# Performance work log

Hardware: AMD Instinct MI355X
Metric: run time of the kernel (lower is better)

## Reference

```python
"""One inference step of a hybrid streaming encoder trunk (DEPTH layers), two request groups sharing weights.

Per layer (pre-RMSNorm, plain residual adds):
  h = x + Mixer(RMSNorm(x));  x' = h + SwiGLU(RMSNorm(h));  final RMSNorm after the stack.
Mixer = parallel branches merged Griffin-style:
  z = xn @ w_in (one combined projection) -> [pool input p | q | k | v | forget logits | branch gate logits]
  branch A: multi-scale trailing-window pooling (windows 2,4,8,16 on 4 channel groups, cumulative-sum form,
            mean minus token, per-group linear map, per-channel scale), lifted to D_MODEL by w_branch_pool
  branch B: forgetting attention (FoX), logit[t,s] += sum_{s<j<=t} log f_j, per-frame causal, no positional
            encoding; prompt group swept in 128-query blocks; lifted to D_MODEL by w_branch_attn
  merged = sigmoid(gA) * A + sigmoid(gB) * B, then one output projection w_out.

Inputs:
  x_prompt   (BATCH, SEQ, D_MODEL)            first SEQ frames of BATCH new streams (positions 0..SEQ-1)
  x_sample   (DEC_BATCH, DEC_SEQ, D_MODEL)    next frames of DEC_BATCH running streams (positions PAST_LEN..)
  cache_k    (DEPTH, DEC_BATCH, PAST_LEN, FOX_HEADS, HEAD_DIM)
  cache_v    (DEPTH, DEC_BATCH, PAST_LEN, FOX_HEADS, HEAD_DIM)
  cache_logf (DEPTH, DEC_BATCH, PAST_LEN, FOX_HEADS)      log forget value per cached row and head
  state_pool (DEPTH, DEC_BATCH, POOL_STATE, POOL_WIDTH)   last 15 pooling-input rows
  weights (leading DEPTH axis except norm_final)
Returns tuple:
  (y_prompt (BATCH, SEQ, D_MODEL), y_sample (DEC_BATCH, DEC_SEQ, D_MODEL),
   k_prompt (DEPTH, BATCH, SEQ, FOX_HEADS, HEAD_DIM), v_prompt (same), logf_prompt (DEPTH, BATCH, SEQ, FOX_HEADS),
   pool_prompt (DEPTH, BATCH, POOL_STATE, POOL_WIDTH),
   k_sample (DEPTH, DEC_BATCH, DEC_SEQ, FOX_HEADS, HEAD_DIM), v_sample (same),
   logf_sample (DEPTH, DEC_BATCH, DEC_SEQ, FOX_HEADS), pool_sample (DEPTH, DEC_BATCH, POOL_STATE, POOL_WIDTH))
"""
import jax, jax.numpy as jnp
from jax import lax

D_MODEL = 1024
BATCH = 1
SEQ = 16384
DEPTH = 1
DEC_BATCH = 32
DEC_SEQ = 32
PAST_LEN = 1024

POOL_WIDTH = 512
POOL_WINDOWS = (2, 4, 8, 16)
POOL_GROUPS = len(POOL_WINDOWS)
POOL_GROUP_DIM = POOL_WIDTH // POOL_GROUPS
POOL_STATE = max(POOL_WINDOWS) - 1
FOX_HEADS = 8
HEAD_DIM = 64
FOX_WIDTH = FOX_HEADS * HEAD_DIM
N_BRANCHES = 2
D_IN = POOL_WIDTH + 3 * FOX_WIDTH + FOX_HEADS + N_BRANCHES * D_MODEL
D_FF = -(-8 * D_MODEL // (3 * 256)) * 256
Q_BLOCK = 128
EPS = 1e-6
NEG_INF = -1e30


def rmsnorm(x, g):
    xf = x.astype(jnp.float32)
    y = xf * lax.rsqrt(jnp.mean(xf * xf, axis=-1, keepdims=True) + EPS)
    return (y * g.astype(jnp.float32)).astype(x.dtype)


def project_in(xn, w_in):
    z = xn @ w_in
    b, t = z.shape[0], z.shape[1]
    idx = [POOL_WIDTH, POOL_WIDTH + FOX_WIDTH, POOL_WIDTH + 2 * FOX_WIDTH,
           POOL_WIDTH + 3 * FOX_WIDTH, POOL_WIDTH + 3 * FOX_WIDTH + FOX_HEADS]
    p, q, k, v, fl, gl = jnp.split(z, idx, axis=-1)
    q = q.reshape(b, t, FOX_HEADS, HEAD_DIM)
    k = k.reshape(b, t, FOX_HEADS, HEAD_DIM)
    v = v.reshape(b, t, FOX_HEADS, HEAD_DIM)
    return p, q, k, v, fl, gl


def pool_mixer(p_ext, pos0, w_group, pool_scale):
    """p_ext: (B, POOL_STATE + T, POOL_WIDTH), history rows then current rows; current row t is at position pos0 + t."""
    b = p_ext.shape[0]
    t = p_ext.shape[1] - POOL_STATE
    pf = p_ext.astype(jnp.float32)
    cs = jnp.cumsum(pf, axis=1)
    cs = jnp.concatenate([jnp.zeros_like(cs[:, :1]), cs], axis=1)
    end = cs[:, POOL_STATE + 1:]
    pos = pos0 + jnp.arange(t)
    outs = []
    for g, w in enumerate(POOL_WINDOWS):
        lo, hi = g * POOL_GROUP_DIM, (g + 1) * POOL_GROUP_DIM
        start = cs[:, POOL_STATE + 1 - w: POOL_STATE + 1 - w + t, lo:hi]
        cnt = jnp.minimum(w, pos + 1).astype(jnp.float32)[None, :, None]
        outs.append((end[..., lo:hi] - start) / cnt)
    pooled = jnp.concatenate(outs, axis=-1)
    d = (pooled - pf[:, POOL_STATE:]).reshape(b, t, POOL_GROUPS, POOL_GROUP_DIM)
    mixed = jnp.einsum('btgc,gcd->btgd', d, w_group.astype(jnp.float32)).reshape(b, t, POOL_WIDTH)
    return (mixed * pool_scale.astype(jnp.float32)).astype(p_ext.dtype)


def fox_attend(q, k, v, cq, ck, qpos, kpos):
    """q (B,Q,H,Dh), k/v (B,K,H,Dh), cq (B,Q,H), ck (B,K,H) cumulative log-forget; per-frame causal."""
    logits = jnp.einsum('bqhd,bkhd->bhqk', q, k).astype(jnp.float32) * (HEAD_DIM ** -0.5)
    bias = jnp.transpose(cq, (0, 2, 1))[..., :, None] - jnp.transpose(ck, (0, 2, 1))[..., None, :]
    mask = kpos[None, :] <= qpos[:, None]
    logits = jnp.where(mask, logits + bias, NEG_INF)
    probs = jax.nn.softmax(logits, axis=-1)
    return jnp.einsum('bhqk,bkhd->bqhd', probs.astype(v.dtype), v)


def fox_prompt(q, k, v, logf):
    b, s = q.shape[0], q.shape[1]
    c = jnp.cumsum(logf.astype(jnp.float32), axis=1)
    kpos = jnp.arange(s)

    def block(i):
        s0 = i * Q_BLOCK
        qb = lax.dynamic_slice_in_dim(q, s0, Q_BLOCK, axis=1)
        cq = lax.dynamic_slice_in_dim(c, s0, Q_BLOCK, axis=1)
        qpos = s0 + jnp.arange(Q_BLOCK)
        return fox_attend(qb, k, v, cq, c, qpos, kpos)

    out = lax.map(block, jnp.arange(s // Q_BLOCK))
    return jnp.transpose(out, (1, 0, 2, 3, 4)).reshape(b, s, FOX_HEADS, HEAD_DIM)


def fox_sample(q, k, v, logf, cache_k, cache_v, cache_logf):
    past = cache_k.shape[1]
    t = q.shape[1]
    k_all = jnp.concatenate([cache_k.astype(k.dtype), k], axis=1)
    v_all = jnp.concatenate([cache_v.astype(v.dtype), v], axis=1)
    logf_all = jnp.concatenate([cache_logf.astype(jnp.float32), logf.astype(jnp.float32)], axis=1)
    c = jnp.cumsum(logf_all, axis=1)
    qpos = past + jnp.arange(t)
    kpos = jnp.arange(past + t)
    return fox_attend(q, k_all, v_all, c[:, past:], c, qpos, kpos)


def merge_branches(o_pool, o_attn, gate_logits, w_branch_pool, w_branch_attn, b_gate, w_out):
    g = jax.nn.sigmoid(gate_logits + b_gate)
    g_pool, g_attn = jnp.split(g, N_BRANCHES, axis=-1)
    b, t = o_attn.shape[0], o_attn.shape[1]
    merged = g_pool * (o_pool @ w_branch_pool) + g_attn * (o_attn.reshape(b, t, FOX_WIDTH) @ w_branch_attn)
    return merged @ w_out


def swiglu(x, w_gate, w_up, w_down):
    return (jax.nn.silu(x @ w_gate) * (x @ w_up)) @ w_down


def setup_inputs(seed: int = 0) -> dict:
    key = jax.random.key(seed)
    ks = jax.random.split(key, 24)
    f32 = jnp.float32
    nrm = lambda k, shape, scale: jax.random.normal(k, shape, f32) * scale
    return {
        "x_prompt": nrm(ks[0], (BATCH, SEQ, D_MODEL), 1.0),
        "x_sample": nrm(ks[1], (DEC_BATCH, DEC_SEQ, D_MODEL), 1.0),
        "cache_k": nrm(ks[2], (DEPTH, DEC_BATCH, PAST_LEN, FOX_HEADS, HEAD_DIM), 1.0),
        "cache_v": nrm(ks[3], (DEPTH, DEC_BATCH, PAST_LEN, FOX_HEADS, HEAD_DIM), 1.0),
        "cache_logf": jax.nn.log_sigmoid(2.0 + nrm(ks[4], (DEPTH, DEC_BATCH, PAST_LEN, FOX_HEADS), 1.0)),
        "state_pool": nrm(ks[5], (DEPTH, DEC_BATCH, POOL_STATE, POOL_WIDTH), 1.0),
        "norm_mix": 1.0 + nrm(ks[6], (DEPTH, D_MODEL), 0.02),
        "w_in": nrm(ks[7], (DEPTH, D_MODEL, D_IN), D_MODEL ** -0.5),
        "b_forget": 2.0 + nrm(ks[8], (DEPTH, FOX_HEADS), 0.1),
        "w_pool_group": nrm(ks[9], (DEPTH, POOL_GROUPS, POOL_GROUP_DIM, POOL_GROUP_DIM), POOL_GROUP_DIM ** -0.5),
        "pool_scale": 1.0 + nrm(ks[10], (DEPTH, POOL_WIDTH), 0.1),
        "w_branch_pool": nrm(ks[11], (DEPTH, POOL_WIDTH, D_MODEL), POOL_WIDTH ** -0.5),
        "w_branch_attn": nrm(ks[12], (DEPTH, FOX_WIDTH, D_MODEL), FOX_WIDTH ** -0.5),
        "b_gate": nrm(ks[13], (DEPTH, N_BRANCHES * D_MODEL), 0.02),
        "w_out": nrm(ks[14], (DEPTH, D_MODEL, D_MODEL), D_MODEL ** -0.5),
        "norm_ffn": 1.0 + nrm(ks[15], (DEPTH, D_MODEL), 0.02),
        "w_ffn_gate": nrm(ks[16], (DEPTH, D_MODEL, D_FF), D_MODEL ** -0.5),
        "w_ffn_up": nrm(ks[17], (DEPTH, D_MODEL, D_FF), D_MODEL ** -0.5),
        "w_ffn_down": nrm(ks[18], (DEPTH, D_FF, D_MODEL), D_FF ** -0.5),
        "norm_final": 1.0 + nrm(ks[19], (D_MODEL,), 0.02),
    }


def reference(x_prompt, x_sample, cache_k, cache_v, cache_logf, state_pool, norm_mix, w_in, b_forget,
              w_pool_group, pool_scale, w_branch_pool, w_branch_attn, b_gate, w_out, norm_ffn,
              w_ffn_gate, w_ffn_up, w_ffn_down, norm_final):
    xp, xs = x_prompt, x_sample
    kp_l, vp_l, fp_l, pp_l, ks_l, vs_l, fs_l, ps_l = [], [], [], [], [], [], [], []
    for l in range(DEPTH):
        xn = rmsnorm(xp, norm_mix[l])
        p, q, k, v, fl, gl = project_in(xn, w_in[l])
        logf = jax.nn.log_sigmoid((fl + b_forget[l]).astype(jnp.float32))
        p_ext = jnp.concatenate([jnp.zeros((p.shape[0], POOL_STATE, POOL_WIDTH), p.dtype), p], axis=1)
        o_pool = pool_mixer(p_ext, 0, w_pool_group[l], pool_scale[l])
        o_attn = fox_prompt(q, k, v, logf)
        xp = xp + merge_branches(o_pool, o_attn, gl, w_branch_pool[l], w_branch_attn[l], b_gate[l], w_out[l])
        xp = xp + swiglu(rmsnorm(xp, norm_ffn[l]), w_ffn_gate[l], w_ffn_up[l], w_ffn_down[l])
        kp_l.append(k)
        vp_l.append(v)
        fp_l.append(logf)
        pp_l.append(p_ext[:, -POOL_STATE:])

        past = cache_k.shape[2]
        xn = rmsnorm(xs, norm_mix[l])
        p, q, k, v, fl, gl = project_in(xn, w_in[l])
        logf = jax.nn.log_sigmoid((fl + b_forget[l]).astype(jnp.float32))
        p_ext = jnp.concatenate([state_pool[l].astype(p.dtype), p], axis=1)
        o_pool = pool_mixer(p_ext, past, w_pool_group[l], pool_scale[l])
        o_attn = fox_sample(q, k, v, logf, cache_k[l], cache_v[l], cache_logf[l])
        xs = xs + merge_branches(o_pool, o_attn, gl, w_branch_pool[l], w_branch_attn[l], b_gate[l], w_out[l])
        xs = xs + swiglu(rmsnorm(xs, norm_ffn[l]), w_ffn_gate[l], w_ffn_up[l], w_ffn_down[l])
        ks_l.append(k)
        vs_l.append(v)
        fs_l.append(logf)
        ps_l.append(p_ext[:, -POOL_STATE:])

    y_prompt = rmsnorm(xp, norm_final)
    y_sample = rmsnorm(xs, norm_final)
    return (y_prompt, y_sample,
            jnp.stack(kp_l), jnp.stack(vp_l), jnp.stack(fp_l), jnp.stack(pp_l),
            jnp.stack(ks_l), jnp.stack(vs_l), jnp.stack(fs_l), jnp.stack(ps_l))
```

## Files before the change

### kernel.hip

```cpp
#include <hip/hip_runtime.h>
#include <hip/hip_cooperative_groups.h>
#include <cstdio>
#include <cstdint>
namespace cg = cooperative_groups;

#define LAS __attribute__((address_space(3)))
typedef unsigned short bf16_t;
typedef short bf16x8 __attribute__((ext_vector_type(8)));
typedef float f32x4 __attribute__((ext_vector_type(4)));
typedef float f32x2 __attribute__((ext_vector_type(2)));
typedef float f32x16 __attribute__((ext_vector_type(16)));
typedef unsigned u32x4 __attribute__((ext_vector_type(4)));
typedef unsigned u32x2 __attribute__((ext_vector_type(2)));
typedef __bf16 bf16x2_t __attribute__((ext_vector_type(2)));

constexpr int DM = 1024, SEQ = 16384, NSAMP = 1024, MROWS = SEQ + NSAMP;
constexpr int PAST = 1024, NH = 8, DIN = 4104, DFF = 2816;
constexpr float EPS = 1e-6f, LOG2E = 1.4426950408889634f, C2 = 0.125f * 1.4426950408889634f;
constexpr size_t O_Y = 0, O_KP = 17825792, O_VP = 26214400, O_LFP = 34603008, O_POOLP = 34734080, O_KS = 34741760, O_VS = 35266048,
                 O_LFS = 35790336, O_POOLS = 35798528;
constexpr size_t MiB = 1u << 20;
constexpr size_t WS_CTL = 0;
constexpr size_t CTL_HNQ = 0, CTL_HNK = 16384, CTL_RSS1 = 32768, CTL_RSS2 = 32768 + 81920, CTL_CTR = 32768 + 2 * 81920, CTL_ZERO_END = CTL_CTR + 256;
constexpr size_t WS_BAR = 208 * 1024;
// ... 492 lines not shown
    asm volatile("s_waitcnt lgkmcnt(0)" ::: "memory");
#pragma unroll
    for (int g = 0; g < 4; ++g) {
        const f32x4 a = *(const LAS f32x4*)(wsf + 8 * g + 4 * hi);
#pragma unroll
        for (int e = 0; e < 4; ++e) {
            bf16_t* o = orow0 + (size_t)(8 * g + 4 * hi + e) * 512 + ql;
            o[0] = cvt1(st.o0[4 * g + e] * a[e]); o[32] = cvt1(st.o1[4 * g + e] * a[e]);
        }
    }
    asm volatile("s_waitcnt lgkmcnt(0)" ::: "memory");
}

__device__ __forceinline__ void attn_prompt_item(int q0, int h, const bf16_t* Qb, const bf16_t* Kb, const bf16_t* Vt, const float* LH2, const float* TT2,
                                                 const float* hnQ, const float* hnK, bf16_t* OA, LAS float* wsf, int lane) {
    const int ql = lane & 31, hi = lane >> 5;
    const int jd = q0 >> 6, qoff = q0 & 63;
    bf16x8 qr[4];
    { const bf16_t* qp = Qb + (size_t)(q0 + ql) * 512 + h * 64 + 8 * hi;
#pragma unroll
      for (int d0 = 0; d0 < 4; ++d0) qr[d0] = *(const bf16x8*)(qp + 16 * d0); }
    const float* lh = LH2 + (size_t)h * SEQ;
    const float cq = lh[q0 + ql];
    float nb;
    { const int t128 = q0 >> 7;
      const float qa = sqrtf(hnQ[(t128 * 8 + h) * 2]), qb = sqrtf(hnQ[(t128 * 8 + h) * 2 + 1]);
      const float kda = sqrtf(hnK[(t128 * 8 + h) * 2]), kdb = sqrtf(hnK[(t128 * 8 + h) * 2 + 1]);
      float ka = fmaxf(hnK[(lane * 8 + h) * 2], hnK[((lane + 64) * 8 + h) * 2]), kb = fmaxf(hnK[(lane * 8 + h) * 2 + 1], hnK[((lane + 64) * 8 + h) * 2 + 1]);
      ka = sqrtf(wave_max(ka)); kb = sqrtf(wave_max(kb));
      nb = 1.02f * (qa * (ka + kda) + qb * (kb + kdb)) + 2.0f; }
    const float l2q0 = __shfl(cq, 0);
    AttnSt st; st.m = -INFINITY; st.l = 0.f;
#pragma unroll
    for (int r = 0; r < 16; ++r) { st.o0[r] = 0.f; st.o1[r] = 0.f; }
    float sub = 0.f;
    for (int j = jd; j >= 0; --j) {
        const bool diag = (j == jd);
        if (!diag) {
            if (nb + l2q0 + sub < -152.f) break;
            sub += TT2[j * 8 + h];
        }
        bf16x8 kf[8], vf[8];
        const bf16_t* kb = Kb + (size_t)(64 * j + ql) * 512 + h * 64 + 8 * hi;
#pragma unroll
        for (int half = 0; half < 2; ++half)
#pragma unroll
            for (int d0 = 0; d0 < 4; ++d0) kf[half * 4 + d0] = *(const bf16x8*)(kb + (size_t)half * 32 * 512 + 16 * d0);
        const bf16_t* vb = Vt + ((size_t)(h * 256 + j) * 64 + ql) * 64 + 8 * hi;
#pragma unroll
        for (int dh = 0; dh < 2; ++dh)
#pragma unroll
            for (int ks = 0; ks < 4; ++ks) vf[dh * 4 + ks] = *(const bf16x8*)(vb + dh * 32 * 64 + 16 * ks);
        const float cqs = cq + sub;
        f32x16 p0, p1;
#pragma unroll
        for (int g = 0; g < 4; ++g) {
            const f32x4 c0 = *(const f32x4*)(lh + 64 * j + 8 * g + 4 * hi), c1 = *(const f32x4*)(lh + 64 * j + 32 + 8 * g + 4 * hi);
#pragma unroll
            for (int e = 0; e < 4; ++e) {
                float b0 = cqs - c0[e], b1 = cqs - c1[e];
                if (diag) { const int kv = 8 * g + 4 * hi + e; if (kv > qoff + ql) b0 = -INFINITY; if (kv + 32 > qoff + ql) b1 = -INFINITY; }
                p0[4 * g + e] = b0; p1[4 * g + e] = b1;
            }
        }
        attn_step<false>(st, qr, kf, vf, p0, p1, wsf, ql, hi);
    }
    attn_finish(st, OA + (size_t)q0 * 512 + h * 64, wsf, ql, hi);
}

__device__ __forceinline__ bf16x8 ldk_f32(const float* p) { const f32x4 a = *(const f32x4*)p, b = *(const f32x4*)(p + 4); return __builtin_bit_cast(bf16x8, pack8(a, b)); }
__device__ __forceinline__ bf16x8 ldv_f32(const float* p) {
    u32x4 w; w.x = cvtpk(p[0], p[512]); w.y = cvtpk(p[1024], p[1536]); w.z = cvtpk(p[8 * 512], p[9 * 512]); w.w = cvtpk(p[10 * 512], p[11 * 512]);
    return __builtin_bit_cast(bf16x8, w);
}
__device__ __forceinline__ void attn_sample_item(int b, int h, const bf16_t* Qb, const float* ck, const float* cv, const float* clf, const float* out, bf16_t* OA, LAS float* wsf, int lane) {
    const int ql = lane & 31, hi = lane >> 5;
    bf16x8 qr[4];
    { const bf16_t* qp = Qb + (size_t)(SEQ + b * 32 + ql) * 512 + h * 64 + 8 * hi;
#pragma unroll
      for (int d0 = 0; d0 < 4; ++d0) qr[d0] = *(const bf16x8*)(qp + 16 * d0); }
    float cq = out[O_LFS + (size_t)(b * 32 + ql) * 8 + h] * LOG2E;
#pragma unroll
    for (int o = 1; o < 32; o <<= 1) { const float t = __shfl_up(cq, o, 32); if (ql >= o) cq += t; }
    AttnSt st; st.m = -INFINITY; st.l = 0.f;
#pragma unroll
    for (int r = 0; r < 16; ++r) { st.o0[r] = 0.f; st.o1[r] = 0.f; }
    bf16x8 kf[8], vf[8];
    {
        if (hi == 0) wsf[ql] = cq;
        asm volatile("s_waitcnt lgkmcnt(0)" ::: "memory");
        f32x16 p0, p1;
#pragma unroll
        for (int g = 0; g < 4; ++g) {
            const f32x4 c0 = *(const LAS f32x4*)(wsf + 8 * g + 4 * hi);
#pragma unroll
            for (int e = 0; e < 4; ++e) { const int kv = 8 * g + 4 * hi + e; p0[4 * g + e] = (kv > ql) ? -INFINITY : cq - c0[e]; p1[4 * g + e] = 0.f; }
        }
        asm volatile("s_waitcnt lgkmcnt(0)" ::: "memory");
        const float* kb = out + O_KS + ((size_t)(b * 32 + ql) * 8 + h) * 64 + 8 * hi;
        const float* vb = out + O_VS + ((size_t)(b * 32 + 4 * hi) * 8 + h) * 64 + ql;
#pragma unroll
        for (int d0 = 0; d0 < 4; ++d0) kf[d0] = ldk_f32(kb + 16 * d0);
#pragma unroll
        for (int dh = 0; dh < 2; ++dh)
#pragma unroll
            for (int ks = 0; ks < 2; ++ks) vf[dh * 4 + ks] = ldv_f32(vb + dh * 32 + (size_t)ks * 16 * 512);
        attn_step<true>(st, qr, kf, vf, p0, p1, wsf, ql, hi);
    }
    float carry = 0.f;
    for (int j = PAST / 64 - 1; j >= 0; --j) {
        const float lfc = clf[((size_t)b * PAST + 64 * j + lane) * 8 + h] * LOG2E;
        float inc = lfc;
#pragma unroll
        for (int o = 1; o < 64; o <<= 1) { const float t = __shfl_down(inc, o); if (lane + o < 64) inc += t; }
        wsf[64 + lane] = inc - lfc + carry;
        carry += __shfl(inc, 0);
        asm volatile("s_waitcnt lgkmcnt(0)" ::: "memory");
#pragma unroll 1
        for (int half = 1; half >= 0; --half) {
            f32x16 p0, p1;
#pragma unroll
            for (int g = 0; g < 4; ++g) {
                const f32x4 c0 = *(const LAS f32x4*)(wsf + 64 + 32 * half + 8 * g + 4 * hi);
#pragma unroll
                for (int e = 0; e < 4; ++e) { p0[4 * g + e] = cq + c0[e]; p1[4 * g + e] = 0.f; }
            }
            const float* kb = ck + (((size_t)b * PAST + 64 * j + 32 * half + ql) * 8 + h) * 64 + 8 * hi;
            const float* vb = cv + (((size_t)b * PAST + 64 * j + 32 * half + 4 * hi) * 8 + h) * 64 + ql;
#pragma unroll
            for (int d0 = 0; d0 < 4; ++d0) kf[d0] = ldk_f32(kb + 16 * d0);
#pragma unroll
            for (int dh = 0; dh < 2; ++dh)
#pragma unroll
                for (int ks = 0; ks < 2; ++ks) vf[dh * 4 + ks] = ldv_f32(vb + dh * 32 + (size_t)ks * 16 * 512);
            attn_step<true>(st, qr, kf, vf, p0, p1, wsf, ql, hi);
        }
    }
    attn_finish(st, OA + (size_t)(SEQ + b * 32) * 512 + h * 64, wsf, ql, hi);
}


constexpr int AT_SLOT = 17408, AT_V = 8192, AT_X = 16384;
#define AT_WAITV(n) asm volatile("s_waitcnt vmcnt(" #n ") lgkmcnt(0)" ::: "memory")
__device__ __forceinline__ void attn_prompt_block(int qb, int h, const bf16_t* Qb, const bf16_t* Kb, const bf16_t* Vt, const u32x4* KX, const float* LH2, const float* TT2,
                                                  const float* hnQ, const float* hnK, bf16_t* OA, LAS unsigned char* lds, LAS float* wsf, LAS float* offs, int wave, int lane) {
    const int ql = lane & 31, hi = lane >> 5, wh = wave >> 1;
    const int q0 = 256 * qb + 32 * wave, qoff = (32 * wave) & 63;
    bf16x8 qr[4];
    { const bf16_t* qp = Qb + (size_t)(q0 + ql) * 512 + h * 64 + 8 * hi;
#pragma unroll
      for (int d0 = 0; d0 < 4; ++d0) qr[d0] = *(const bf16x8*)(qp + 16 * d0); }
    const float* lh = LH2 + (size_t)h * SEQ;
    const float cq = lh[q0 + ql];
    float nbL;
    { const int ta = 2 * qb, tb2 = 2 * qb + 1;
      const float qa = sqrtf(fmaxf(hnQ[(ta * 8 + h) * 2], hnQ[(tb2 * 8 + h) * 2])), qbn = sqrtf(fmaxf(hnQ[(ta * 8 + h) * 2 + 1], hnQ[(tb2 * 8 + h) * 2 + 1]));
      const float kda = sqrtf(fmaxf(hnK[(ta * 8 + h) * 2], hnK[(tb2 * 8 + h) * 2])), kdb = sqrtf(fmaxf(hnK[(ta * 8 + h) * 2 + 1], hnK[(tb2 * 8 + h) * 2 + 1]));
      float ka = fmaxf(hnK[(lane * 8 + h) * 2], hnK[((lane + 64) * 8 + h) * 2]), kb = fmaxf(hnK[(lane * 8 + h) * 2 + 1], hnK[((lane + 64) * 8 + h) * 2 + 1]);
      ka = sqrtf(wave_max(ka)); kb = sqrtf(wave_max(kb));
      nbL = 1.02f * (qa * (ka + kda) + qbn * (kb + kdb)) + 2.0f + lh[256 * qb]; }
    const float tb0 = TT2[(4 * qb) * 8 + h], tb1 = TT2[(4 * qb + 1) * 8 + h], tb2v = TT2[(4 * qb + 2) * 8 + h];
    const float pre1 = tb0, pre2 = tb0 + tb1, pre3 = pre2 + tb2v;
    const float prew = (wh == 0) ? 0.f : (wh == 1) ? pre1 : (wh == 2) ? pre2 : pre3;
    int count = 4 * qb;
    { float carry = 0.f;
      for (int base = 0; base < 4 * qb; base += 64) {
          const int i = base + lane, j = 4 * qb - 1 - i;
          const float tt = (j >= 0) ? TT2[j * 8 + h] : 0.f;
          float inc = tt;
#pragma unroll
          for (int o = 1; o < 64; o <<= 1) { const float t = __shfl_up(inc, o); if (lane >= o) inc += t; }
          const float sexcl = inc - tt + carry;
          const bool cond = (j < 0) || (nbL + sexcl < -152.f);
          if (j >= 0) offs[i] = inc + carry;
          const unsigned long long bal = __ballot(cond);
          if (bal) { count = base + (int)__ffsll((long long)bal) - 1; break; }
          carry += __shfl(inc, 63);
      } }
    const int NT = 4 + count, jmax = 4 * qb + 3;
    const int r8 = 8 * wave + (lane >> 3), cc = (lane & 7) ^ ((r8 >> 1) & 7);
    const bf16_t* ksrc = Kb + (size_t)r8 * 512 + h * 64 + 8 * cc;
    const bf16_t* vsrc = Vt + ((size_t)(h * 256) * 64 + r8) * 64 + 8 * cc;
    const u32x4* xsrc = KX + (size_t)h * SEQ + lane;
    const int swz = (ql >> 1) & 7;
    int fo[4];
#pragma unroll
    for (int d0 = 0; d0 < 4; ++d0) fo[d0] = ql * 128 + 16 * ((2 * d0 + hi) ^ swz);
#define AT_DMA(tt_) do { const int j_ = jmax - (tt_); LAS unsigned char* sl_ = lds + ((tt_) % 3) * AT_SLOT; \
        __builtin_amdgcn_global_load_lds((const unsigned*)(ksrc + (size_t)j_ * 64 * 512), (LAS unsigned*)(sl_ + wave * 1024), 16, 0, 0); \
        __builtin_amdgcn_global_load_lds((const unsigned*)(vsrc + (size_t)j_ * 4096), (LAS unsigned*)(sl_ + AT_V + wave * 1024), 16, 0, 0); \
        if (wave == 0) __builtin_amdgcn_global_load_lds((const unsigned*)(xsrc + (size_t)j_ * 64), (LAS unsigned*)(sl_ + AT_X), 16, 0, 0); } while (0)
    AT_DMA(0); AT_DMA(1);
    AttnSt st; st.m = -INFINITY; st.l = 0.f;
#pragma unroll
    for (int r = 0; r < 16; ++r) { st.o0[r] = 0.f; st.o1[r] = 0.f; }
    bf16x8 qx;
#pragma unroll
    for (int e = 0; e < 8; ++e) qx[e] = (hi == 0 && e < 2) ? (short)0xBF80 : (short)0;
    const bf16x8 zero8 = (bf16x8){0, 0, 0, 0, 0, 0, 0, 0};
    const int jd = 4 * qb + wh;
    for (int t = 0; t < NT; ++t) {
        if (t + 1 < NT) { if (wave == 0) AT_WAITV(3); else AT_WAITV(2); } else AT_WAITV(0);
        __builtin_amdgcn_s_barrier();
        if (t + 2 < NT) AT_DMA(t + 2);
        const int j = jmax - t;
        if (j > jd) continue;
        float off;
        if (t < 4) { const int kk = 3 - t; const float prek = (kk == 0) ? 0.f : (kk == 1) ? pre1 : (kk == 2) ? pre2 : pre3; off = prew - prek; }
        else off = prew + offs[t - 4];
        const float cqs = cq + off;
        const LAS unsigned char* sl = lds + (t % 3) * AT_SLOT;
        f32x16 p0, p1;
        if (j == jd) {
#pragma unroll
            for (int r = 0; r < 16; ++r) { const int kv = crow(r, hi); p0[r] = (kv > qoff + ql) ? -INFINITY : cqs; p1[r] = (kv + 32 > qoff + ql) ? -INFINITY : cqs; }
        } else {
#pragma unroll
            for (int r = 0; r < 16; ++r) { p0[r] = cqs; p1[r] = cqs; }
        }
        { bf16x8 x0 = *(const LAS bf16x8*)(sl + AT_X + 16 * ql), x1 = *(const LAS bf16x8*)(sl + AT_X + 16 * (ql + 32));
          if (hi) { x0 = zero8; x1 = zero8; }
          p0 = MFMA32(x0, qx, p0); p1 = MFMA32(x1, qx, p1); }
        bf16x8 kf[8], vf[8];
#pragma unroll
        for (int half = 0; half < 2; ++half)
#pragma unroll
            for (int d0 = 0; d0 < 4; ++d0) { kf[half * 4 + d0] = *(const LAS bf16x8*)(sl + half * 4096 + fo[d0]); vf[half * 4 + d0] = *(const LAS bf16x8*)(sl + AT_V + half * 4096 + fo[d0]); }
        attn_step<false>(st, qr, kf, vf, p0, p1, wsf, ql, hi);
    }
#undef AT_DMA
    attn_finish(st, OA + (size_t)q0 * 512 + h * 64, wsf, ql, hi);
}

__device__ __forceinline__ void attn_sample_block(int b, int h, const bf16_t* Qb, const float* ck, const float* cv, const float* clf, const float* out, bf16_t* OA,
                                                  LAS unsigned char* lds, LAS float* wsf, int wave, int lane, int tid) {
    const int ql = lane & 31, hi = lane >> 5;
    bf16x8 qr[4];
    { const bf16_t* qp = Qb + (size_t)(SEQ + b * 32 + ql) * 512 + h * 64 + 8 * hi;
#pragma unroll
      for (int d0 = 0; d0 < 4; ++d0) qr[d0] = *(const bf16x8*)(qp + 16 * d0); }
    float cq = out[O_LFS + (size_t)(b * 32 + ql) * 8 + h] * LOG2E;
#pragma unroll
    for (int o = 1; o < 32; o <<= 1) { const float t = __shfl_up(cq, o, 32); if (ql >= o) cq += t; }
    LAS float* segt = (LAS float*)(lds + 68608);
    const int s0 = 128 * wave;
    const float lf0 = clf[((size_t)b * PAST + s0 + 2 * lane) * 8 + h] * LOG2E, lf1 = clf[((size_t)b * PAST + s0 + 2 * lane + 1) * 8 + h] * LOG2E;
    float inc = lf0 + lf1;
#pragma unroll
    for (int o = 1; o < 64; o <<= 1) { const float t = __shfl_down(inc, o); if (lane + o < 64) inc += t; }
    if (lane == 0) segt[wave] = inc;
    __syncthreads();
    float carry = 0.f;
#pragma unroll
    for (int w2 = 1; w2 < 8; ++w2) if (w2 > wave) carry += segt[w2];
    { const float s1 = inc - lf0 - lf1 + carry; *(LAS f32x2*)(wsf + 128 + 2 * lane) = (f32x2){s1 + lf1, s1}; }
    asm volatile("s_waitcnt lgkmcnt(0)" ::: "memory");
    AttnSt st; st.m = -INFINITY; st.l = 0.f;
#pragma unroll
    for (int r = 0; r < 16; ++r) { st.o0[r] = 0.f; st.o1[r] = 0.f; }
    bf16x8 kf[8], vf[8];
#pragma unroll 1
    for (int ht = 3; ht >= 0; --ht) {
        f32x16 p0, p1;
#pragma unroll
        for (int g = 0; g < 4; ++g) {
            const f32x4 c0 = *(const LAS f32x4*)(wsf + 128 + 32 * ht + 8 * g + 4 * hi);
#pragma unroll
            for (int e = 0; e < 4; ++e) { p0[4 * g + e] = cq + c0[e]; p1[4 * g + e] = 0.f; }
        }
        const float* kb = ck + (((size_t)b * PAST + s0 + 32 * ht + ql) * 8 + h) * 64 + 8 * hi;
        const float* vb = cv + (((size_t)b * PAST + s0 + 32 * ht + 4 * hi) * 8 + h) * 64 + ql;
#pragma unroll
        for (int d0 = 0; d0 < 4; ++d0) kf[d0] = ldk_f32(kb + 16 * d0);
#pragma unroll
        for (int dh = 0; dh < 2; ++dh)
#pragma unroll
            for (int ks = 0; ks < 2; ++ks) vf[dh * 4 + ks] = ldv_f32(vb + dh * 32 + (size_t)ks * 16 * 512);
        attn_step<true>(st, qr, kf, vf, p0, p1, wsf, ql, hi);
    }
    if (wave == 7) {
        if (hi == 0) wsf[ql] = cq;
        asm volatile("s_waitcnt lgkmcnt(0)" ::: "memory");
        f32x16 p0, p1;
#pragma unroll
        for (int g = 0; g < 4; ++g) {
            const f32x4 c0 = *(const LAS f32x4*)(wsf + 8 * g + 4 * hi);
#pragma unroll
            for (int e = 0; e < 4; ++e) { const int kv = 8 * g + 4 * hi + e; p0[4 * g + e] = (kv > ql) ? -INFINITY : cq - c0[e]; p1[4 * g + e] = 0.f; }
        }
        asm volatile("s_waitcnt lgkmcnt(0)" ::: "memory");
        const float* kb = out + O_KS + ((size_t)(b * 32 + ql) * 8 + h) * 64 + 8 * hi;
        const float* vb = out + O_VS + ((size_t)(b * 32 + 4 * hi) * 8 + h) * 64 + ql;
#pragma unroll
        for (int d0 = 0; d0 < 4; ++d0) kf[d0] = ldk_f32(kb + 16 * d0);
#pragma unroll
        for (int dh = 0; dh < 2; ++dh)
#pragma unroll
            for (int ks = 0; ks < 2; ++ks) vf[dh * 4 + ks] = ldv_f32(vb + dh * 32 + (size_t)ks * 16 * 512);
        attn_step<true>(st, qr, kf, vf, p0, p1, wsf, ql, hi);
    }
    LAS float* po = (LAS float*)(lds + wave * 8448);
    const float lt = st.l + __shfl_xor(st.l, 32);
#pragma unroll
    for (int r = 0; r < 16; ++r) { po[crow(r, hi) * 64 + ql] = st.o0[r]; po[crow(r, hi) * 64 + 32 + ql] = st.o1[r]; }
    if (hi == 0) { po[2048 + ql] = st.m; po[2080 + ql] = lt; }
    __syncthreads();
    { const int q = tid >> 4, d4 = (tid & 15) * 4;
      float mw[8], M = -INFINITY;
#pragma unroll
      for (int w2 = 0; w2 < 8; ++w2) { mw[w2] = ((const LAS float*)(lds + w2 * 8448))[2048 + q]; M = fmaxf(M, mw[w2]); }
      float L = 0.f; f32x4 O = (f32x4){0.f, 0.f, 0.f, 0.f};
#pragma unroll
      for (int w2 = 0; w2 < 8; ++w2) { const LAS float* pw = (const LAS float*)(lds + w2 * 8448); const float wg = __builtin_amdgcn_exp2f(mw[w2] - M);
          L += wg * pw[2080 + q]; O = O + *(const LAS f32x4*)(pw + q * 64 + d4) * wg; }
      const float inv = 1.0f / L;
      u32x2 w; w.x = cvtpk(O[0] * inv, O[1] * inv); w.y = cvtpk(O[2] * inv, O[3] * inv);
      *(u32x2*)(OA + (size_t)(SEQ + b * 32 + q) * 512 + h * 64 + d4) = w; }
    __syncthreads();
}

constexpr int PL_STRIDE = 136;
template <int W>
__device__ __forceinline__ void pool_fill(int rt, int g, const float* P, const float* state_pool, LAS bf16_t* At, int tid) {
    const int cq = tid & 31, rg = tid >> 5;
    const int row0 = rt * 128 + 8 * rg, col = g * 128 + 4 * cq;
    const bool prompt = rt < 128;
    const float* pb; const float* hb; int nh;
    if (prompt) { pb = P + (size_t)row0 * 512 + col; hb = nullptr; nh = row0; }
    else { const int rs = row0 - SEQ, b = rs >> 5, tl0 = rs & 31; pb = P + (size_t)row0 * 512 + col; hb = state_pool + (size_t)(b * 15 + 15 + tl0) * 512 + col; nh = tl0; }
    auto ld = [&](int rr) -> f32x4 {
        if (rr + nh >= 0) return *(const f32x4*)(pb + (ptrdiff_t)rr * 512);
        if (hb) return *(const f32x4*)(hb + (ptrdiff_t)rr * 512);
        return (f32x4){0.f, 0.f, 0.f, 0.f};
    };
    f32x4 s = ld(-(W - 1));
#pragma unroll
    for (int i = 1; i < W - 1; ++i) s = s + ld(i - (W - 1));
    f32x4 cur = ld(0);
    s = s + cur;
#pragma unroll
    for (int i = 0; i < 8; ++i) {
        if (i > 0) { cur = ld(i); s = s + (cur - ld(i - W)); }
        float cnt = (float)W;
        if (prompt) { const int t = row0 + i; cnt = (float)((t + 1 < W) ? (t + 1) : W); }
        const f32x4 d = s * __builtin_amdgcn_rcpf(cnt) - cur;
        u32x2 w; w.x = cvtpk(d[0], d[1]); w.y = cvtpk(d[2], d[3]);
        *(LAS u32x2*)(At + (8 * rg + i) * PL_STRIDE + 4 * cq) = w;
    }
}
__device__ __forceinline__ void pool_item(int rt, int g, const float* P, const float* state_pool, const bf16_t* Wpg, const float* pool_scale, bf16_t* OP, LAS unsigned char* lds, int tid) {
    LAS bf16_t* At = (LAS bf16_t*)lds; LAS bf16_t* Bt = At + 128 * PL_STRIDE;
    if (g == 0) pool_fill<2>(rt, g, P, state_pool, At, tid);
    else if (g == 1) pool_fill<4>(rt, g, P, state_pool, At, tid);
    else if (g == 2) pool_fill<8>(rt, g, P, state_pool, At, tid);
    else pool_fill<16>(rt, g, P, state_pool, At, tid);
#pragma unroll
    for (int i = 0; i < 4; ++i) { const int idx = tid + 512 * i, n = idx >> 4, kc = (idx & 15) * 8;
        *(LAS u32x4*)(Bt + n * PL_STRIDE + kc) = *(const u32x4*)(Wpg + (size_t)g * 16384 + n * 128 + kc); }
    __syncthreads();
    const int wid = tid >> 6, lane = tid & 63, ql = lane & 31, hi = lane >> 5;
    const int r0 = 32 * (wid & 3), c0 = 64 * (wid >> 2);
    f32x16 a0, a1;
#pragma unroll
    for (int r = 0; r < 16; ++r) { a0[r] = 0.f; a1[r] = 0.f; }
#pragma unroll
    for (int ks = 0; ks < 8; ++ks) {
        const bf16x8 af = *(const LAS bf16x8*)(At + (r0 + ql) * PL_STRIDE + 16 * ks + 8 * hi);
        const bf16x8 b0 = *(const LAS bf16x8*)(Bt + (c0 + ql) * PL_STRIDE + 16 * ks + 8 * hi);
        const bf16x8 b1 = *(const LAS bf16x8*)(Bt + (c0 + 32 + ql) * PL_STRIDE + 16 * ks + 8 * hi);
        a0 = MFMA32(af, b0, a0); a1 = MFMA32(af, b1, a1);
    }
    const float s0 = pool_scale[g * 128 + c0 + ql], s1 = pool_scale[g * 128 + c0 + 32 + ql];
#pragma unroll
    for (int r = 0; r < 16; ++r) {
        bf16_t* o = OP + (size_t)(rt * 128 + r0 + crow(r, hi)) * 512 + g * 128 + c0 + ql;
        o[0] = cvt1(a0[r] * s0); o[32] = cvt1(a1[r] * s1);
    }
    __syncthreads();
}

__device__ __forceinline__ void tr_item(const float* W, int ldw, int Kdim, bf16_t* WT, int drow0, int k0, int n0src, LAS float* scr, int lane) {
// ... 94 lines not shown
        if (tid < 2) bst[tid] = 0u;
        if (bx == 0) {
            for (int i = tid; i < XCD_BAR_WORDS; i += NTHREADS) barw[i] = 0u;
            asm volatile("s_waitcnt vmcnt(0)" ::: "memory"); __syncthreads();
            if (tid == 0) { __builtin_amdgcn_fence(__ATOMIC_RELEASE, "agent"); asm volatile("s_waitcnt vmcnt(0)" ::: "memory"); __hip_atomic_store(startw, BAR_MAGIC, __ATOMIC_RELAXED, __HIP_MEMORY_SCOPE_AGENT); }
        } else if (tid == 0) {
            while (__hip_atomic_load(startw, __ATOMIC_RELAXED, __HIP_MEMORY_SCOPE_AGENT) != BAR_MAGIC) __builtin_amdgcn_s_sleep(2);
            __builtin_amdgcn_fence(__ATOMIC_ACQUIRE, "agent");
        }
        __syncthreads();
        xbar = xcd_barrier_post(barw, bst);
    }
    const int gw = bx * 8 + wave, NGW = G * 8;
    unsigned char* ws = p.ws; float* out = p.out;
    const float* x_prompt = p.in[0]; const float* x_sample = p.in[1]; const float* cache_k = p.in[2]; const float* cache_v = p.in[3];
    const float* cache_logf = p.in[4]; const float* state_pool = p.in[5]; const float* norm_mix = p.in[6]; const float* w_in = p.in[7];
    const float* b_forget = p.in[8]; const float* w_pool_group = p.in[9]; const float* pool_scale = p.in[10]; const float* w_branch_pool = p.in[11];
    const float* w_branch_attn = p.in[12]; const float* b_gate = p.in[13]; const float* w_out = p.in[14]; const float* norm_ffn = p.in[15];
    const float* w_ffn_gate = p.in[16]; const float* w_ffn_up = p.in[17]; const float* w_ffn_down = p.in[18]; const float* norm_final = p.in[19];
    float* hnQ = (float*)(ws + WS_CTL + CTL_HNQ); float* hnK = (float*)(ws + WS_CTL + CTL_HNK);
    float* rss1 = (float*)(ws + WS_CTL + CTL_RSS1); float* rss2 = (float*)(ws + WS_CTL + CTL_RSS2);
    unsigned* ctr = (unsigned*)(ws + WS_CTL + CTL_CTR); unsigned* flag3 = ctr + 16; unsigned* flag4 = ctr + 32;
    bf16_t* X2b = (bf16_t*)(ws + WS_OP);
    float* PA = (float*)(ws + WS_Q); float* PB = (float*)(ws + WS_OP);
    float* TT2 = (float*)(ws + WS_TT); float* LH2 = (float*)(ws + WS_LH); u32x4* KX = (u32x4*)(ws + WS_KX);
    bf16_t* W1t = (bf16_t*)(ws + WS_W1); bf16_t* Wbp = (bf16_t*)(ws + WS_WBP); bf16_t* Wba = (bf16_t*)(ws + WS_WBA); bf16_t* Wo = (bf16_t*)(ws + WS_WO);
    bf16_t* Wgu = (bf16_t*)(ws + WS_WGU); bf16_t* Wd = (bf16_t*)(ws + WS_WD); bf16_t* Wpg = (bf16_t*)(ws + WS_WPG);
    bf16_t* XN = (bf16_t*)(ws + WS_XN); bf16_t* MG = (bf16_t*)(ws + WS_XN); bf16_t* Gt = (bf16_t*)(ws + WS_G); bf16_t* HN = (bf16_t*)(ws + WS_G);
    float* PART = (float*)(ws + WS_XN);
    float* Pf = (float*)(ws + WS_P); bf16_t* Qb = (bf16_t*)(ws + WS_Q); bf16_t* Kb = (bf16_t*)(ws + WS_K); bf16_t* Vt = (bf16_t*)(ws + WS_V);
    bf16_t* OP = (bf16_t*)(ws + WS_OP); bf16_t* OA = (bf16_t*)(ws + WS_OA); bf16_t* Tf = (bf16_t*)(ws + WS_T); bf16_t* HF = (bf16_t*)(ws + WS_HF);
    const int lo = p.ph_lo, hi_ph = p.ph_hi;
#define IN(k) (lo <= (k) && (k) < hi_ph)
#define SEAM(k) do { if (IN(k) && IN((k) + 1)) xcd_barrier(xbar); } while (0)

    if (IN(0)) {
        for (size_t i = (size_t)bx * NTHREADS + tid; i < CTL_ZERO_END / 4; i += (size_t)G * NTHREADS) ((unsigned*)(ws + WS_CTL))[i] = 0u;
        LAS float* wf = (LAS float*)(lds + 73728);
        for (int i = tid; i < 8192; i += NTHREADS) wf[i] = w_in[(size_t)(i >> 3) * DIN + 2048 + (i & 7)];
        LAS float* scr = (LAS float*)(lds + wave * 8704);
        constexpr int I1 = 16 * 128, I8 = 32;
        for (int it = gw; it < I1 + I8; it += NGW) {
            int r = it;
            if (r < I1) { const int kb = r / 128, nb = r % 128, n0 = 32 * nb; tr_item(w_in, DIN, 1024, W1t, n0, 64 * kb, n0 < 2048 ? n0 : n0 + 8, scr, lane); continue; } r -= I1;
            { const int g = r >> 3, kb = (r >> 2) & 1, nb = r & 3; tr_item(w_pool_group + (size_t)g * 16384, 128, 128, Wpg + (size_t)g * 16384, 32 * nb, 64 * kb, 32 * nb, scr, lane); }
        }
        __syncthreads();
        f32x4 wfa[4][4], wfb[4][4];
#pragma unroll
        for (int j = 0; j < 4; ++j)
#pragma unroll
            for (int e = 0; e < 4; ++e) { const LAS float* wp = wf + (4 * lane + 256 * j + e) * 8; wfa[j][e] = *(const LAS f32x4*)wp; wfb[j][e] = *(const LAS f32x4*)(wp + 4); }
        f32x4 nv[4];
        if (gw < MROWS) { const float* xr = (gw < SEQ) ? x_prompt + (size_t)gw * DM : x_sample + (size_t)(gw - SEQ) * DM;
#pragma unroll
            for (int j = 0; j < 4; ++j) nv[j] = *(const f32x4*)(xr + 4 * lane + 256 * j); }
        for (int m = gw; m < MROWS; m += NGW) {
            f32x4 v[4]; float ss = 0.f;
#pragma unroll
            for (int j = 0; j < 4; ++j) { v[j] = nv[j]; ss += (v[j][0] * v[j][0] + v[j][1] * v[j][1]) + (v[j][2] * v[j][2] + v[j][3] * v[j][3]); }
            { const int m2 = m + NGW;
              if (m2 < MROWS) { const float* xr = (m2 < SEQ) ? x_prompt + (size_t)m2 * DM : x_sample + (size_t)(m2 - SEQ) * DM;
#pragma unroll
                  for (int j = 0; j < 4; ++j) nv[j] = *(const f32x4*)(xr + 4 * lane + 256 * j); } }
            const float rstd = rsqrtf(wave_sum(ss) * (1.0f / DM) + EPS);
            float fl[8];
#pragma unroll
            for (int hh = 0; hh < 8; ++hh) fl[hh] = 0.f;
#pragma unroll
            for (int j = 0; j < 4; ++j) {
                const f32x4 gm = *(const f32x4*)(norm_mix + 4 * lane + 256 * j);
                v[j] = v[j] * rstd * gm;
                u32x2 w; w.x = cvtpk(v[j][0], v[j][1]); w.y = cvtpk(v[j][2], v[j][3]);
                *(u32x2*)(XN + (size_t)m * DM + 4 * lane + 256 * j) = w;
#pragma unroll
                for (int e = 0; e < 4; ++e) {
                    const f32x4 wa = wfa[j][e], wb = wfb[j][e];
                    fl[0] += v[j][e] * wa[0]; fl[1] += v[j][e] * wa[1]; fl[2] += v[j][e] * wa[2]; fl[3] += v[j][e] * wa[3];
                    fl[4] += v[j][e] * wb[0]; fl[5] += v[j][e] * wb[1]; fl[6] += v[j][e] * wb[2]; fl[7] += v[j][e] * wb[3];
                }
            }
            float mine = 0.f;
#pragma unroll
            for (int hh = 0; hh < 8; ++hh) { const float t = wave_sum(fl[hh]); if (lane == hh) mine = t; }
            if (lane < 8) {
                const float z = mine + b_forget[lane];
                const float lf = fminf(z, 0.f) - log1pf(expf(-fabsf(z)));
                if (m < SEQ) out[O_LFP + (size_t)m * 8 + lane] = lf; else out[O_LFS + (size_t)(m - SEQ) * 8 + lane] = lf;
            }
        }
        __syncthreads();
    }
    SEAM(0);

    if (IN(1)) {
        pg8::Gemm g{XN, W1t, MROWS, 4096, 1024, nullptr, nullptr}; pg8::StaticOrder S; S.init(MROWS, 4096, G, bx, 1024);
        Epi1 E{Pf, Qb, Kb, Vt, Gt, b_gate, out, (unsigned*)hnQ, (unsigned*)hnK};
        pg8::gemm_phase<Epi1, pg8::StaticOrder, true, true>(lds, g, S, E);
        {
            const int rem = 1088 % G; const bool helper = (rem == 0) || (bx >= rem);
            if (helper) {
                const int nh = (rem == 0) ? G : G - rem, hidx = (rem == 0) ? bx : bx - rem;
                for (int tile = hidx; tile < 256; tile += nh) {
                    float inc = out[O_LFP + (size_t)(64 * tile + lane) * 8 + wave] * LOG2E;
        #pragma unroll
                    for (int o = 1; o < 64; o <<= 1) { const float t = __shfl_up(inc, o); if (lane >= o) inc += t; }
                    LH2[(size_t)wave * SEQ + 64 * tile + lane] = inc;
                    { const unsigned hb = cvtpk(inc, 0.f) & 0xffffu; const float hf = __uint_as_float(hb << 16); const unsigned lb = cvtpk(inc - hf, 0.f) & 0xffffu;
                      KX[(size_t)wave * SEQ + 64 * tile + lane] = (u32x4){hb | (lb << 16), 0u, 0u, 0u}; }
                    if (lane == 63) TT2[tile * 8 + wave] = inc;
                }
                LAS float* scr = (LAS float*)(lds + wave * 8704);
                constexpr int I2 = 8 * 32, I3 = 8 * 32, I4 = 16 * 32, I5 = 16 * 88, I6 = 16 * 88, I7 = 44 * 32;
                for (int it = hidx * 8 + wave; it < I2 + I3 + I4 + I5 + I6 + I7; it += nh * 8) {
                    int r = it;
                    if (r < I2) { const int kb = r / 32, nb = r % 32; tr_item(w_branch_pool, 1024, 512, Wbp, 32 * nb, 64 * kb, 32 * nb, scr, lane); continue; } r -= I2;
                    if (r < I3) { const int kb = r / 32, nb = r % 32; tr_item(w_branch_attn, 1024, 512, Wba, 32 * nb, 64 * kb, 32 * nb, scr, lane); continue; } r -= I3;
                    if (r < I4) { const int kb = r / 32, nb = r % 32; tr_item(w_out, 1024, 1024, Wo, 32 * nb, 64 * kb, 32 * nb, scr, lane); continue; } r -= I4;
                    if (r < I5) { const int kb = r / 88, nb = r % 88, n0 = 32 * nb; tr_item(w_ffn_gate, DFF, 1024, Wgu, 256 * (n0 >> 7) + (n0 & 127), 64 * kb, n0, scr, lane); continue; } r -= I5;
                    if (r < I6) { const int kb = r / 88, nb = r % 88, n0 = 32 * nb; tr_item(w_ffn_up, DFF, 1024, Wgu, 256 * (n0 >> 7) + 128 + (n0 & 127), 64 * kb, n0, scr, lane); continue; } r -= I6;
                    { const int kb = r / 32, nb = r % 32; tr_item(w_ffn_down, 1024, DFF, Wd, 32 * nb, 64 * kb, 32 * nb, scr, lane); }
                }
            }
        }
    }
    SEAM(1);

    if (IN(2)) {
        LAS float* wsf = (LAS float*)(lds + 69632) + wave * 256;
        LAS unsigned* sitem = (LAS unsigned*)(lds + 69632 + 8 * 1024);
        for (int i3 = bx; i3 < 544; i3 += G) pool_item(i3 >> 2, i3 & 3, Pf, state_pool, Wpg, pool_scale, OP, lds, tid);
        LAS float* offs = (LAS float*)(lds + 80000);
        for (;;) {
            if (tid == 0) sitem[0] = atomicAdd(ctr, 1u);
            __syncthreads();
            const int item = (int)sitem[0];
            __syncthreads();
            if (item >= 768) break;
            const int tri = item / 3, rm = item - 3 * tri;
            if (rm == 0) attn_sample_block(tri >> 3, tri & 7, Qb, cache_k, cache_v, cache_logf, out, OA, lds, wsf, wave, lane, tid);
            else { const int i2 = 2 * tri + rm - 1, h = i2 & 7, qb256 = 63 - (i2 >> 3);
                   attn_prompt_block(qb256, h, Qb, Kb, Vt, KX, LH2, TT2, hnQ, hnK, OA, lds, wsf, offs, wave, lane); }
        }
    }
    SEAM(2);

    if (IN(3)) {
        { pg8::Gemm g{OP, Wbp, MROWS, 1024, 512, OA, Wba}; Order3a S; S.init(G, bx); Epi3<0> E{Tf, Gt, MG, PA}; pg8::gemm_phase<Epi3<0>, Order3a, true, true>(lds, g, S, E); }
        { pg8::Gemm g{OA, Wba, SEQ, 1024, 512, nullptr, nullptr}; pg8::StaticOrder S; S.init(SEQ, 1024, G, bx, 512); Epi3<1> E{Tf, Gt, MG, PA}; pg8::gemm_phase<Epi3<1>, pg8::StaticOrder, true, true>(lds, g, S, E); }
    }
    SEAM(3);

    if (IN(4)) {
        const int hb = G - 1 - bx, nhb = (G < NSAMP / 8) ? G : NSAMP / 8;
        if (hb < nhb) for (int r = hb * 8 + wave; r < NSAMP; r += nhb * 8) {
            const bf16_t* grow = Gt + (size_t)(SEQ + r) * 2048;
#pragma unroll
            for (int j = 0; j < 4; ++j) {
                const int c = 4 * lane + 256 * j;
                const f32x4 a = *(const f32x4*)(PA + (size_t)r * 1024 + c) + *(const f32x4*)(PA + (size_t)(NSAMP + r) * 1024 + c);
                const f32x4 bq = *(const f32x4*)(PA + (size_t)(2 * NSAMP + r) * 1024 + c) + *(const f32x4*)(PA + (size_t)(3 * NSAMP + r) * 1024 + c);
                const u32x2 ga = *(const u32x2*)(grow + c), gb = *(const u32x2*)(grow + 1024 + c);
                const float m0 = a[0] * __uint_as_float(ga.x << 16) + bq[0] * __uint_as_float(gb.x << 16), m1 = a[1] * __uint_as_float(ga.x & 0xffff0000u) + bq[1] * __uint_as_float(gb.x & 0xffff0000u);
                const float m2 = a[2] * __uint_as_float(ga.y << 16) + bq[2] * __uint_as_float(gb.y << 16), m3 = a[3] * __uint_as_float(ga.y & 0xffff0000u) + bq[3] * __uint_as_float(gb.y & 0xffff0000u);
                u32x2 w; w.x = cvtpk(m0, m1); w.y = cvtpk(m2, m3);
                st_wt64(MG + (size_t)(SEQ + r) * 1024 + c, w.x, w.y);
            }
        }
        if (hb < nhb) {
            asm volatile("s_waitcnt vmcnt(0)" ::: "memory"); __syncthreads();
            if (tid == 0) __hip_atomic_fetch_add(flag3, 8u * (unsigned)((NSAMP / 8 - hb + nhb - 1) / nhb), __ATOMIC_RELAXED, __HIP_MEMORY_SCOPE_AGENT);
        }
        pg8::Gemm g{MG, Wo, MROWS, 1024, 1024, nullptr, nullptr}; Order4 S; S.init(G, bx, flag3);
        Epi4 E{x_prompt, x_sample, out + O_Y, HN, norm_ffn, rss1, PB};
        pg8::gemm_phase<Epi4, Order4, true, true>(lds, g, S, E);
    }
    SEAM(4);

    if (IN(5)) {
        const int rem5 = 1496 % G; const bool fin = (rem5 == 0) || (bx >= rem5);
        const int nh5 = (rem5 == 0) ? G : G - rem5, hidx5 = (rem5 == 0) ? bx : bx - rem5;
        if (fin) for (int r = hidx5 * 8 + wave; r < NSAMP; r += nh5 * 8) {
            float ss = 0.f;
#pragma unroll
            for (int j = 0; j < 4; ++j) {
                const int c = 4 * lane + 256 * j;
                f32x4 v = *(const f32x4*)(x_sample + (size_t)r * 1024 + c);
#pragma unroll
                for (int ch = 0; ch < 4; ++ch) v = v + *(const f32x4*)(PB + (size_t)(ch * NSAMP + r) * 1024 + c);
                *(f32x4*)(out + O_Y + (size_t)(SEQ + r) * 1024 + c) = v;
                const f32x4 nw = *(const f32x4*)(norm_ffn + c);
                u32x2 w; w.x = cvtpk(v[0] * nw[0], v[1] * nw[1]); w.y = cvtpk(v[2] * nw[2], v[3] * nw[3]);
                st_wt64(HN + (size_t)(SEQ + r) * 1024 + c, w.x, w.y);
                ss += (v[0] * v[0] + v[1] * v[1]) + (v[2] * v[2] + v[3] * v[3]);
            }
            ss = wave_sum(ss);
            if (lane == 0) __hip_atomic_store((unsigned*)(rss1 + SEQ + r), __float_as_uint(ss), __ATOMIC_RELAXED, __HIP_MEMORY_SCOPE_AGENT);
        }
        if (fin && hidx5 < NSAMP / 8) {
            asm volatile("s_waitcnt vmcnt(0)" ::: "memory"); __syncthreads();
            if (tid == 0) __hip_atomic_fetch_add(flag4, 8u * (unsigned)((NSAMP / 8 - hidx5 + nh5 - 1) / nh5), __ATOMIC_RELAXED, __HIP_MEMORY_SCOPE_AGENT);
        }
        pg8::Gemm g{HN, Wgu, MROWS, 2 * DFF, 1024, nullptr, nullptr}; LAS float* lrs = (LAS float*)(lds + 131072 + 1024); Order5 S; S.init(G, bx, flag4, rss1, lrs);
        Epi5 E{HF, lrs, 0};
        pg8::gemm_phase<Epi5, Order5, true, true>(lds, g, S, E);
    }
    SEAM(5);

    if (IN(6)) {
        pg8::Gemm g{HF, Wd, MROWS, 1024, DFF, nullptr, nullptr}; Order6 S; S.init(G, bx);
        Epi6 E{out + O_Y, PART, X2b};
        pg8::gemm_phase<Epi6, Order6, true, true>(lds, g, S, E);
    }
    SEAM(6);

    if (IN(7)) {
        for (int m = gw; m < MROWS; m += NGW) {
            float* y = out + O_Y + (size_t)m * DM;
            f32x4 v[4]; float ss = 0.f;
            if (m < SEQ) {
#pragma unroll
                for (int j = 0; j < 4; ++j) { const u32x2 w = *(const u32x2*)(X2b + (size_t)m * DM + 4 * lane + 256 * j);
                    v[j] = (f32x4){__uint_as_float(w.x << 16), __uint_as_float(w.x & 0xffff0000u), __uint_as_float(w.y << 16), __uint_as_float(w.y & 0xffff0000u)}; }
            } else {
#pragma unroll
                for (int j = 0; j < 4; ++j) v[j] = *(const f32x4*)(y + 4 * lane + 256 * j);
            }
            if (m >= SEQ) {
                for (int ch = 0; ch < 11; ++ch) {
                    const float* pp = PART + (size_t)ch * (NSAMP * 1024) + (size_t)(m - SEQ) * 1024;
#pragma unroll
                    for (int j = 0; j < 4; ++j) v[j] = v[j] + *(const f32x4*)(pp + 4 * lane + 256 * j);
                }
            }
#pragma unroll
            for (int j = 0; j < 4; ++j) ss += (v[j][0] * v[j][0] + v[j][1] * v[j][1]) + (v[j][2] * v[j][2] + v[j][3] * v[j][3]);
            const float rstd = rsqrtf(wave_sum(ss) * (1.0f / DM) + EPS);
#pragma unroll
            for (int j = 0; j < 4; ++j) {
                const f32x4 gm = *(const f32x4*)(norm_final + 4 * lane + 256 * j);
                __builtin_nontemporal_store(v[j] * rstd * gm, (f32x4*)(y + 4 * lane + 256 * j));
            }
        }
    }
    if (p.ph_hi - p.ph_lo > 1 && bx == 0 && tid == 0) __hip_atomic_store(startw, 0u, __ATOMIC_RELAXED, __HIP_MEMORY_SCOPE_AGENT);
#undef IN
#undef SEAM
}

#ifndef N_LAUNCHES
#define N_LAUNCHES 1
#endif

extern "C" void kernel_launch(void* const* d_in, const int* in_sizes, int n_in, void* d_out, int out_size, void* d_ws, size_t ws_size, hipStream_t stream) {
    static int grid = 0;
    if (grid == 0) {
        int dev = 0, cus = 0, per_cu = 0;
        hipGetDevice(&dev);
        hipDeviceGetAttribute(&cus, hipDeviceAttributeMultiprocessorCount, dev);
        hipFuncSetAttribute((const void*)fwd_kernel, hipFuncAttributeMaxDynamicSharedMemorySize, LDS_BYTES);
        hipOccupancyMaxActiveBlocksPerMultiprocessor(&per_cu, (const void*)fwd_kernel, NTHREADS, LDS_BYTES);
        if (per_cu < 1) per_cu = 1;
        grid = cus * per_cu;
        (void)hipGetLastError();
    }
    Params p{};
    for (int i = 0; i < 20; ++i) p.in[i] = (const float*)d_in[i];
    p.out = (float*)d_out; p.ws = (unsigned char*)d_ws;
#if N_LAUNCHES == 1
    p.ph_lo = 0; p.ph_hi = 8;
    void* args[] = {&p};
    hipError_t e = hipLaunchCooperativeKernel((const void*)fwd_kernel, dim3(grid), dim3(NTHREADS), args, LDS_BYTES, stream);
    if (e != hipSuccess) fprintf(stderr, "cooperative launch failed: %s (grid %d)\n", hipGetErrorString(e), grid);
#else
    for (int k = 0; k < 8; ++k) {
        p.ph_lo = k; p.ph_hi = k + 1;
        hipLaunchKernelGGL(fwd_kernel, dim3(grid), dim3(NTHREADS), LDS_BYTES, stream, p);
    }
#endif
}
```

Baseline: 777.4 us.

## Add dynamic early exit to prompt attention tiles using running row-max bound

In the prompt FoX attention block, each wave writes the minimum running max from its diagonal tile to LDS. Later key tiles are then skipped once a score bound plus the cumulative decay falls below the exp threshold relative to that max. The change also rebuilds the decay-bias MFMA operand per iteration and pins the LDS fragment offsets in registers. Separately, the sample-row merge in stage 4 is simplified to one row per wave with a fixed flag increment. This relies on the bound being conservative and on every wave agreeing on the break, since a break taken inside the barrier loop could desynchronise the block. The stage 4 change also assumes the grid has enough blocks to cover all rows.

After: 774.9 us. About the same (-0.3%).

```diff
diff --git a/kernel.hip b/kernel.hip
--- a/kernel.hip
+++ b/kernel.hip
@@ -668,13 +668,14 @@
       for (int d0 = 0; d0 < 4; ++d0) qr[d0] = *(const bf16x8*)(qp + 16 * d0); }
     const float* lh = LH2 + (size_t)h * SEQ;
     const float cq = lh[q0 + ql];
-    float nbL;
+    float nbL, nb2;
     { const int ta = 2 * qb, tb2 = 2 * qb + 1;
       const float qa = sqrtf(fmaxf(hnQ[(ta * 8 + h) * 2], hnQ[(tb2 * 8 + h) * 2])), qbn = sqrtf(fmaxf(hnQ[(ta * 8 + h) * 2 + 1], hnQ[(tb2 * 8 + h) * 2 + 1]));
       const float kda = sqrtf(fmaxf(hnK[(ta * 8 + h) * 2], hnK[(tb2 * 8 + h) * 2])), kdb = sqrtf(fmaxf(hnK[(ta * 8 + h) * 2 + 1], hnK[(tb2 * 8 + h) * 2 + 1]));
       float ka = fmaxf(hnK[(lane * 8 + h) * 2], hnK[((lane + 64) * 8 + h) * 2]), kb = fmaxf(hnK[(lane * 8 + h) * 2 + 1], hnK[((lane + 64) * 8 + h) * 2 + 1]);
       ka = sqrtf(wave_max(ka)); kb = sqrtf(wave_max(kb));
-      nbL = 1.02f * (qa * (ka + kda) + qbn * (kb + kdb)) + 2.0f + lh[256 * qb]; }
+      nbL = 1.02f * (qa * (ka + kda) + qbn * (kb + kdb)) + 2.0f + lh[256 * qb];
+      nb2 = 1.02f * (qa * ka + qbn * kb) + 2.0f + lh[256 * qb]; }
     const float tb0 = TT2[(4 * qb) * 8 + h], tb1 = TT2[(4 * qb + 1) * 8 + h], tb2v = TT2[(4 * qb + 2) * 8 + h];
     const float pre1 = tb0, pre2 = tb0 + tb1, pre3 = pre2 + tb2v;
     const float prew = (wh == 0) ? 0.f : (wh == 1) ? pre1 : (wh == 2) ? pre2 : pre3;
@@ -710,14 +711,16 @@
     AttnSt st; st.m = -INFINITY; st.l = 0.f;
 #pragma unroll
     for (int r = 0; r < 16; ++r) { st.o0[r] = 0.f; st.o1[r] = 0.f; }
-    bf16x8 qx;
-#pragma unroll
-    for (int e = 0; e < 8; ++e) qx[e] = (hi == 0 && e < 2) ? (short)0xBF80 : (short)0;
-    const bf16x8 zero8 = (bf16x8){0, 0, 0, 0, 0, 0, 0, 0};
     const int jd = 4 * qb + wh;
+    float mmin = 0.f;
     for (int t = 0; t < NT; ++t) {
         if (t + 1 < NT) { if (wave == 0) AT_WAITV(3); else AT_WAITV(2); } else AT_WAITV(0);
         __builtin_amdgcn_s_barrier();
+        if (t >= 4) {
+            if (t == 4) { const LAS float* mw = offs + 256; mmin = fminf(fminf(fminf(mw[0], mw[1]), fminf(mw[2], mw[3])), fminf(fminf(mw[4], mw[5]), fminf(mw[6], mw[7]))); }
+            const float sex = (t == 4) ? 0.f : offs[t - 5];
+            if (nb2 + sex - mmin < -152.f) break;
+        }
         if (t + 2 < NT) AT_DMA(t + 2);
         const int j = jmax - t;
         if (j > jd) continue;
@@ -735,14 +738,19 @@
             for (int r = 0; r < 16; ++r) { p0[r] = cqs; p1[r] = cqs; }
         }
         { bf16x8 x0 = *(const LAS bf16x8*)(sl + AT_X + 16 * ql), x1 = *(const LAS bf16x8*)(sl + AT_X + 16 * (ql + 32));
-          if (hi) { x0 = zero8; x1 = zero8; }
-          p0 = MFMA32(x0, qx, p0); p1 = MFMA32(x1, qx, p1); }
+          u32x4 qxw; qxw.x = hi ? 0u : 0xBF80BF80u; qxw.y = 0u; qxw.z = 0u; qxw.w = 0u;
+          const bf16x8 qxv = __builtin_bit_cast(bf16x8, qxw);
+          p0 = MFMA32(x0, qxv, p0); p1 = MFMA32(x1, qxv, p1); }
         bf16x8 kf[8], vf[8];
+        int f0 = fo[0], f1 = fo[1], f2 = fo[2], f3 = fo[3];
+        asm volatile("" : "+v"(f0), "+v"(f1), "+v"(f2), "+v"(f3));
+        const int fq4[4] = {f0, f1, f2, f3};
 #pragma unroll
         for (int half = 0; half < 2; ++half)
 #pragma unroll
-            for (int d0 = 0; d0 < 4; ++d0) { kf[half * 4 + d0] = *(const LAS bf16x8*)(sl + half * 4096 + fo[d0]); vf[half * 4 + d0] = *(const LAS bf16x8*)(sl + AT_V + half * 4096 + fo[d0]); }
+            for (int d0 = 0; d0 < 4; ++d0) { kf[half * 4 + d0] = *(const LAS bf16x8*)(sl + fq4[d0] + half * 4096); vf[half * 4 + d0] = *(const LAS bf16x8*)(sl + fq4[d0] + (AT_V + half * 4096)); }
         attn_step<false>(st, qr, kf, vf, p0, p1, wsf, ql, hi);
+        if (j == jd) { const float wm = -wave_max(-st.m); if (lane == 0) offs[256 + wave] = wm; }
     }
 #undef AT_DMA
     attn_finish(st, OA + (size_t)q0 * 512 + h * 64, wsf, ql, hi);
@@ -1143,9 +1151,9 @@
     SEAM(3);
 
     if (IN(4)) {
-        const int hb = G - 1 - bx, nhb = (G < NSAMP / 8) ? G : NSAMP / 8;
-        if (hb < nhb) for (int r = hb * 8 + wave; r < NSAMP; r += nhb * 8) {
-            const bf16_t* grow = Gt + (size_t)(SEQ + r) * 2048;
+        const int hb = G - 1 - bx, hgw = hb * 8 + wave;
+        if (hgw < NSAMP) {
+            const int r = hgw; const bf16_t* grow = Gt + (size_t)(SEQ + r) * 2048;
 #pragma unroll
             for (int j = 0; j < 4; ++j) {
                 const int c = 4 * lane + 256 * j;
@@ -1158,9 +1166,9 @@
                 st_wt64(MG + (size_t)(SEQ + r) * 1024 + c, w.x, w.y);
             }
         }
-        if (hb < nhb) {
+        if (hb * 8 < NSAMP) {
             asm volatile("s_waitcnt vmcnt(0)" ::: "memory"); __syncthreads();
-            if (tid == 0) __hip_atomic_fetch_add(flag3, 8u * (unsigned)((NSAMP / 8 - hb + nhb - 1) / nhb), __ATOMIC_RELAXED, __HIP_MEMORY_SCOPE_AGENT);
+            if (tid == 0) __hip_atomic_fetch_add(flag3, 8u, __ATOMIC_RELAXED, __HIP_MEMORY_SCOPE_AGENT);
         }
         pg8::Gemm g{MG, Wo, MROWS, 1024, 1024, nullptr, nullptr}; Order4 S; S.init(G, bx, flag3);
         Epi4 E{x_prompt, x_sample, out + O_Y, HN, norm_ffn, rss1, PB};
```
